# Performance work log

Measured on AMD Instinct MI355X. Metric: run time of the kernel, lower is better.

The kernel has to match this reference:

```python
import math
import jax
import jax.numpy as jnp
from jax import lax
import numpy as np

D_MODEL = 1024
BATCH = 4
SEQ = 4096
DEPTH = 2

GRID_W = 64
CTX_LEN = 256

N_BRANCH = 4
BRANCH_W = 256

S5_WIDTH = BRANCH_W
S5_GROUP = 16
S5_GROUPS = S5_WIDTH // S5_GROUP
S5_STATE = 64
S5_DT_MIN = 1e-3
S5_DT_MAX = 1e-1

HY_WIDTH = BRANCH_W
HY_ORDER = 2
HY_BANDS = 16
HY_EMB = 2 * HY_BANDS + 1
HY_FFN = 64
HY_SHORT = 3
HY_DECAY_TARGET = 1e-2
HY_FAST_DECAY_PCT = 0.3
HY_SLOW_DECAY_PCT = 1.5
HY_MIN_DECAY = math.log(HY_DECAY_TARGET) / HY_SLOW_DECAY_PCT
HY_MAX_DECAY = math.log(HY_DECAY_TARGET) / HY_FAST_DECAY_PCT

NA_HEADS = 4
NA_HEAD_DIM = BRANCH_W // NA_HEADS
NA_WIN_H = 8
NA_WIN_W = 16

SW_HEADS = 4
SW_KV_HEADS = 2
SW_HEAD_DIM = BRANCH_W // SW_HEADS
SW_WINDOW = 128
SW_BLOCK = 128

MLP_HIDDEN = 4 * D_MODEL
ROPE_BASE = 10000.0
LN_EPS = 1e-6
NEG_INF = -1e30
DEEPNORM_ALPHA = (2 * DEPTH) ** 0.25
DEEPNORM_BETA = (8 * DEPTH) ** -0.25

IN_WIDTHS = (S5_WIDTH, 3 * HY_WIDTH, 3 * BRANCH_W, (SW_HEADS + 2 * SW_KV_HEADS) * SW_HEAD_DIM, N_BRANCH * D_MODEL)
IN_TOTAL = sum(IN_WIDTHS)
IN_CUTS = tuple(int(v) for v in np.cumsum(IN_WIDTHS)[:-1])

F32 = jnp.float32


def _layernorm(x, gain=None, bias=None):
    xf = x.astype(F32)
    mu = jnp.mean(xf, axis=-1, keepdims=True)
    var = jnp.mean(jnp.square(xf - mu), axis=-1, keepdims=True)
    y = (xf - mu) * lax.rsqrt(var + LN_EPS)
    if gain is not None:
        y = y * gain.astype(F32) + bias.astype(F32)
    return y.astype(x.dtype)


def _modulate(x, shift, scale):
    return x * (1.0 + scale) + shift


def _softmax(s):
    return jax.nn.softmax(s.astype(F32), axis=-1)


def _axial_rope(n_tokens, head_dim):
    t = jnp.arange(n_tokens, dtype=jnp.int32)
    row = (t // GRID_W).astype(F32)
    col = (t % GRID_W).astype(F32)
    half = head_dim // 2
    inv = ROPE_BASE ** (-(jnp.arange(0, half, 2, dtype=F32) / half))
    ang = jnp.concatenate([row[:, None] * inv, col[:, None] * inv], axis=-1)
    return jnp.cos(ang), jnp.sin(ang)


def _apply_rope(x, cos, sin):
    xf = x.astype(F32)
    x1, x2 = jnp.split(xf, 2, axis=-1)
    c = cos[None, :, None, :]
    s = sin[None, :, None, :]
    return jnp.concatenate([x1 * c - x2 * s, x1 * s + x2 * c], axis=-1).astype(x.dtype)


def _s5_discretise(lam_re, lam_im, log_dt, b_re, b_im):
    lam_re = lam_re.astype(F32)
    lam_im = lam_im.astype(F32)
    dt = jnp.exp(log_dt.astype(F32))[:, None]
    mag = jnp.exp(lam_re * dt)
    a_re = mag * jnp.cos(lam_im * dt)
    a_im = mag * jnp.sin(lam_im * dt)
    den = lam_re ** 2 + lam_im ** 2
    f_re = ((a_re - 1.0) * lam_re + a_im * lam_im) / den
    f_im = (a_im * lam_re - (a_re - 1.0) * lam_im) / den
    b_re = b_re.astype(F32)
    b_im = b_im.astype(F32)
    bb_re = f_re[..., None] * b_re - f_im[..., None] * b_im
    bb_im = f_re[..., None] * b_im + f_im[..., None] * b_re
    return a_re, a_im, bb_re, bb_im


def _diag_scan(a_re, a_im, bu_re, bu_im, h0_re, h0_im, reverse):
    if reverse:
        bu_re = jnp.flip(bu_re, axis=1)
        bu_im = jnp.flip(bu_im, axis=1)
    bu_re = bu_re.at[:, 0].add(a_re * h0_re - a_im * h0_im)
    bu_im = bu_im.at[:, 0].add(a_re * h0_im + a_im * h0_re)
    ar = jnp.broadcast_to(a_re, bu_re.shape)
    ai = jnp.broadcast_to(a_im, bu_im.shape)

    def combine(e1, e2):
        a1r, a1i, b1r, b1i = e1
        a2r, a2i, b2r, b2i = e2
        return (a2r * a1r - a2i * a1i, a2r * a1i + a2i * a1r,
                a2r * b1r - a2i * b1i + b2r, a2r * b1i + a2i * b1r + b2i)

    _, _, h_re, h_im = lax.associative_scan(combine, (ar, ai, bu_re, bu_im), axis=1)
    if reverse:
        h_re = jnp.flip(h_re, axis=1)
        h_im = jnp.flip(h_im, axis=1)
    return h_re, h_im


def _s5_readout(h_re, h_im, c_re, c_im):
    b_, l_ = h_re.shape[:2]
    y = jnp.einsum('blgp,gnp->blgn', h_re, c_re) - jnp.einsum('blgp,gnp->blgn', h_im, c_im)
    return y.reshape(b_, l_, S5_WIDTH)


def _s5_glu(y, w_glu):
    g = jax.nn.gelu(y)
    return g * jax.nn.sigmoid(g @ w_glu.astype(F32))


def _s5_branch(u_lat, u_ctx, lam_re, lam_im, log_dt, b_re, b_im, c_re, c_im, d, w_glu, need_ctx_out):
    b_, n_lat, _ = u_lat.shape
    n_ctx = u_ctx.shape[1]
    ul = u_lat.astype(F32).reshape(b_, n_lat, S5_GROUPS, S5_GROUP)
    uc = u_ctx.astype(F32).reshape(b_, n_ctx, S5_GROUPS, S5_GROUP)
    zero = jnp.zeros((b_, S5_GROUPS, S5_STATE), F32)
    d = d.astype(F32)
    y_lat = d * u_lat.astype(F32)
    y_ctx = d * u_ctx.astype(F32) if need_ctx_out else None
    for direction in range(2):
        reverse = direction == 1
        a_re, a_im, bb_re, bb_im = _s5_discretise(lam_re[direction], lam_im[direction], log_dt[direction],
                                                  b_re[direction], b_im[direction])
        cr = c_re[direction].astype(F32)
        ci = c_im[direction].astype(F32)
        hc_re, hc_im = _diag_scan(a_re, a_im, jnp.einsum('blgn,gpn->blgp', uc, bb_re),
                                  jnp.einsum('blgn,gpn->blgp', uc, bb_im), zero, zero, reverse)
        end = 0 if reverse else n_ctx - 1
        hl_re, hl_im = _diag_scan(a_re, a_im, jnp.einsum('blgn,gpn->blgp', ul, bb_re),
                                  jnp.einsum('blgn,gpn->blgp', ul, bb_im), hc_re[:, end], hc_im[:, end], reverse)
        y_lat = y_lat + _s5_readout(hl_re, hl_im, cr, ci)
        if need_ctx_out:
            y_ctx = y_ctx + _s5_readout(hc_re, hc_im, cr, ci)
    out_lat = _s5_glu(y_lat, w_glu).astype(u_lat.dtype)
    out_ctx = _s5_glu(y_ctx, w_glu).astype(u_ctx.dtype) if need_ctx_out else None
    return out_lat, out_ctx


def _depthwise_conv(x, w, b):
    y = lax.conv_general_dilated(x, w.astype(x.dtype), window_strides=(1,), padding='SAME',
                                 dimension_numbers=('NWC', 'WIO', 'NWC'), feature_group_count=x.shape[-1])
    return y + b.astype(x.dtype)


def _hyena_filters(n_tokens, freq, w1, b1, w2, b2, w3):
    pos = jnp.arange(n_tokens, dtype=F32)[:, None]
    t = pos / max(n_tokens - 1, 1)
    bands = jnp.linspace(1e-4, HY_BANDS - 1, HY_BANDS, dtype=F32)[None]
    ang = 2.0 * math.pi * bands * pos / n_tokens
    feats = jnp.concatenate([t, jnp.cos(ang), -jnp.sin(ang)], axis=-1)
    freq = freq.astype(F32)
    h = jnp.sin(freq[0] * (feats @ w1.astype(F32) + b1.astype(F32)))
    h = jnp.sin(freq[1] * (h @ w2.astype(F32) + b2.astype(F32)))
    h = (h @ w3.astype(F32)).reshape(n_tokens, 2, HY_ORDER, HY_WIDTH)
    deltas = jnp.abs(jnp.linspace(HY_MIN_DECAY, HY_MAX_DECAY, HY_WIDTH, dtype=F32))
    return h * jnp.exp(-t[:, :, None, None] * deltas)


def _two_sided_fftconv(u, k_fwd, k_bwd):
    n = u.shape[1]
    k = jnp.concatenate([k_fwd, jnp.zeros_like(k_fwd[:1]), jnp.flip(k_bwd[1:], axis=0)], axis=0)
    k_f = jnp.fft.rfft(k, axis=0)
    u_f = jnp.fft.rfft(u.astype(F32), n=2 * n, axis=1)
    y = jnp.fft.irfft(u_f * k_f[None], n=2 * n, axis=1)[:, :n]
    return y.astype(u.dtype)


def _hyena_seq(z, conv_w, conv_b, freq, w1, b1, w2, b2, w3, bias):
    n = z.shape[1]
    z = _depthwise_conv(z, conv_w, conv_b)
    v, x1, x2 = jnp.split(z, 3, axis=-1)
    filt = _hyena_filters(n, freq, w1, b1, w2, b2, w3)
    for o, gate in enumerate((x1, x2)):
        v = gate * (_two_sided_fftconv(v, filt[:, 0, o], filt[:, 1, o]) + bias[o].astype(v.dtype) * v)
    return v


def _hyena_branch(z_lat, z_ctx, conv_w, conv_b, freq, w1, b1, w2, b2, w3, bias, need_ctx_out):
    out_lat = _hyena_seq(z_lat, conv_w, conv_b, freq, w1, b1, w2, b2, w3, bias)
    out_ctx = _hyena_seq(z_ctx, conv_w, conv_b, freq, w1, b1, w2, b2, w3, bias) if need_ctx_out else None
    return out_lat, out_ctx


def _ctx_attention(q, k, v, sink):
    b_, n, n_heads, dh = q.shape
    n_kv = k.shape[2]
    qg = q.reshape(b_, n, n_kv, n_heads // n_kv, dh)
    s = jnp.einsum('bqkgd,bckd->bkgqc', qg, k).astype(F32) * dh ** -0.5
    if sink is not None:
        s_sink = jnp.broadcast_to(sink.astype(F32).reshape(n_kv, n_heads // n_kv)[None, :, :, None, None],
                                  s.shape[:-1] + (1,))
        s = jnp.concatenate([s, s_sink], axis=-1)
    p = _softmax(s)[..., :n].astype(v.dtype)
    o = jnp.einsum('bkgqc,bckd->bqkgd', p, v)
    return o.reshape(b_, n, n_heads * dh)


def _neighbourhood_attention(q, k, v, k_ctx, v_ctx, rpb):
    b_, n, n_heads, dh = q.shape
    rows = n // GRID_W
    kh = min(NA_WIN_H, rows)
    scale = dh ** -0.5
    qg = q.reshape(b_, rows, GRID_W, n_heads, dh)
    kg = k.reshape(b_, rows, GRID_W, n_heads, dh)
    vg = v.reshape(b_, rows, GRID_W, n_heads, dh)
    r = jnp.arange(rows)
    row_idx = jnp.clip(r - kh // 2, 0, rows - kh)[:, None] + jnp.arange(kh)[None]
    kb = kg[:, row_idx]
    vb = vg[:, row_idx]
    col = jnp.arange(GRID_W)
    col_start = jnp.clip(col - NA_WIN_W // 2, 0, GRID_W - NA_WIN_W)
# ... rest of the reference not shown
```

## Files before the change

### kernel.hip

```cpp
#include <hip/hip_runtime.h>
#include <hip/hip_cooperative_groups.h>
#include <stdint.h>
#include <stdio.h>
namespace cg = cooperative_groups;

#ifndef SINGLE_LAUNCH
#define SINGLE_LAUNCH 1
#endif

#define DI __device__ __forceinline__
typedef unsigned short u16;
typedef __attribute__((ext_vector_type(8))) short bf16x8;
typedef __attribute__((ext_vector_type(4))) short bf16x4;
typedef __attribute__((ext_vector_type(16))) float f32x16;
typedef __attribute__((ext_vector_type(4))) unsigned u32x4;

constexpr int D = 1024, NBATCH = 4, SEQ = 4096, CTX = 256;
constexpr int NLAT = NBATCH * SEQ, NCTX = NBATCH * CTX, NROW = NLAT + NCTX;
constexpr int ZW = 1152, INTOT = 6400, TOKS = SEQ + CTX;
constexpr int NCHUNK = 68;
constexpr float LN_EPS = 1e-6f;
constexpr float ALPHA = 1.41421356237f;

constexpr size_t OFF_MOD = 0;
// ... 538 lines not shown
      const u16 *kb, *vb;
      pf(i + 1, kb, vb);
#pragma unroll
      for (int j = 0; j < 4; ++j) { gk[j] = *(const u32x4*)(kb + (size_t)(kr + 8 * j) * ZW + kc); gv[j] = *(const u32x4*)(vb + (size_t)(vr + 16 * j) * TOKS + vc); }
    }
    bf16x8 kf[4], vf[4];
#pragma unroll
    for (int ks = 0; ks < 4; ++ks) kf[ks] = *(const bf16x8*)(cur + r * AT_KLD + ks * 16 + h * 8);
#pragma unroll
    for (int s2 = 0; s2 < 2; ++s2) {
      union { uint2 u[2]; bf16x8 v; } va, vb2;
      const u16* v0 = cur + 32 * AT_KLD + r * AT_VLD + 16 * s2 + 4 * h;
      va.u[0] = *(const uint2*)(v0); va.u[1] = *(const uint2*)(v0 + 8);
      vb2.u[0] = *(const uint2*)(v0 + 32 * AT_VLD); vb2.u[1] = *(const uint2*)(v0 + 32 * AT_VLD + 8);
      vf[2 * s2] = va.v; vf[2 * s2 + 1] = vb2.v;
    }
    attn_compute(S, qf, kf, vf, [&](int e, float s) { return sf(i, e, s); });
    if (more) {
#pragma unroll
      for (int j = 0; j < 4; ++j) { *(u32x4*)(nxt + (kr + 8 * j) * AT_KLD + kc) = gk[j]; *(uint2*)(nxt + 32 * AT_KLD + (vr + 16 * j) * AT_VLD + vc) = make_uint2(gv[j][0], gv[j][1]); *(uint2*)(nxt + 32 * AT_KLD + (vr + 16 * j) * AT_VLD + vc + 4) = make_uint2(gv[j][2], gv[j][3]); }
    }
  }
}
DI void attn_finish(AttnSt& S, bool has_sink, float sink, u16* __restrict__ dst  ) {
  const int h = (tidx() & 63) >> 5;
  float l = S.l + __shfl_xor(S.l, 32);
  float scale;
  if (has_sink) { float mf = fmaxf(S.m, sink); float e = __expf(S.m - mf); l = l * e + __expf(sink - mf); scale = e / l; }
  else scale = 1.f / l;
#pragma unroll
  for (int g = 0; g < 4; ++g) {
    uint2 o;
    o.x = pack2(S.o0[4 * g] * scale, S.o0[4 * g + 1] * scale); o.y = pack2(S.o0[4 * g + 2] * scale, S.o0[4 * g + 3] * scale);
    *(uint2*)(dst + 8 * g + 4 * h) = o;
    o.x = pack2(S.o1[4 * g] * scale, S.o1[4 * g + 1] * scale); o.y = pack2(S.o1[4 * g + 2] * scale, S.o1[4 * g + 3] * scale);
    *(uint2*)(dst + 32 + 8 * g + 4 * h) = o;
  }
}
DI void load_q(bf16x8 (&qf)[4], const u16* __restrict__ qp) {
#pragma unroll
  for (int ks = 0; ks < 4; ++ks) qf[ks] = *(const bf16x8*)(qp + ks * 16);
}
DI void na_item(const Params& p, int l, int item, u16* lds) {
  const int lane = tidx() & 63, r = lane & 31, h = lane >> 5;
  const int half = item & 1, gr = (item >> 1) & 63, hd = (item >> 7) & 3, b = item >> 9;
  const u16* Z = (const u16*)(p.ws + OFF_ZMIX);
  const u16* vt_head = (const u16*)(p.ws + OFF_VTNA) + (size_t)(b * 256 + hd * 64) * TOKS;
  const int qc = half * 32 + r, qrow = b * 4096 + gr * 64 + qc;
  bf16x8 qf[4];
  load_q(qf, Z + (size_t)qrow * ZW + 256 + hd * 64 + h * 8);
  AttnSt S; attn_init(S);
  const int row0 = min(max(gr - 4, 0), 56);
  const int cs = min(max(qc - 8, 0), 48);
  const float* rpb = p.in[25] + (size_t)(l * 4 + hd) * 15 * 31 + (row0 - gr + 7) * 31 + 15 - qc;
  const u16* kcolb = Z + 512 + hd * 64;
  attn_run(S, qf, 24,
    [&](int i, const u16*& kb, const u16*& vb) {
      const int tok0 = i < 16 ? (row0 + (i >> 1)) * 64 + (i & 1) * 32 : 4096 + (i - 16) * 32;
      const int krow = i < 16 ? b * 4096 + tok0 : NLAT + b * 256 + (i - 16) * 32;
      kb = kcolb + (size_t)krow * ZW; vb = vt_head + tok0;
    },
    [&](int i, int e, float s) {
      if (i >= 16) return s;
      const int kc2 = (i & 1) * 32 + crow(e, h);
      const bool ok = kc2 >= cs && kc2 < cs + 16;
      return ok ? s + rpb[(i >> 1) * 31 + kc2] : -1e30f;
    }, lds);
  attn_finish(S, false, 0.f, (u16*)(p.ws + OFF_BR) + (size_t)qrow * D + 512 + hd * 64);
}
DI void sw_item(const Params& p, int l, int item, u16* lds) {
  const int lane = tidx() & 63, r = lane & 31, h = lane >> 5;
  const int qt = item & 127, qh = (item >> 7) & 3, b = item >> 9, kvh = qh >> 1;
  const u16* Z = (const u16*)(p.ws + OFF_ZMIX);
  const u16* vt_head = (const u16*)(p.ws + OFF_VTSW) + (size_t)(b * 128 + kvh * 64) * TOKS;
  const int qpos = qt * 32 + r, qrow = b * 4096 + qpos;
  bf16x8 qf[4];
  load_q(qf, Z + (size_t)qrow * ZW + 768 + qh * 64 + h * 8);
  AttnSt S; attn_init(S);
  const int kb_lo = max(qt - 4, 0), kb_hi = min(qt + 4, 127), nl = kb_hi - kb_lo + 1;
  const u16* kcolb = Z + 1024 + kvh * 64;
  attn_run(S, qf, nl + 8,
    [&](int i, const u16*& kb, const u16*& vb) {
      const int tok0 = i < nl ? (kb_lo + i) * 32 : 4096 + (i - nl) * 32;
      const int krow = i < nl ? b * 4096 + tok0 : NLAT + b * 256 + (i - nl) * 32;
      kb = kcolb + (size_t)krow * ZW; vb = vt_head + tok0;
    },
    [&](int i, int e, float s) {
      if (i >= nl) return s;
      const int d = (kb_lo + i) * 32 + crow(e, h) - qpos;
      return (d <= 128 && d >= -128) ? s : -1e30f;
    }, lds);
  attn_finish(S, true, p.in[26][l * 4 + qh], (u16*)(p.ws + OFF_BR) + (size_t)qrow * D + 768 + qh * 64);
}
DI void ctxattn_item(const Params& p, int l, int item, u16* lds) {
  const int lane = tidx() & 63, r = lane & 31, h = lane >> 5;
  const int qt = item & 7, hd = (item >> 3) & 3, b = (item >> 5) & 3, which = item >> 7;
  const u16* Z = (const u16*)(p.ws + OFF_ZMIX);
  const int qrow = NLAT + b * 256 + qt * 32 + r;
  const int kvh = hd >> 1;
  const int qcol = which == 0 ? 256 + hd * 64 : 768 + hd * 64, kcol = which == 0 ? 512 + hd * 64 : 1024 + kvh * 64;
  const u16* vt_head = which == 0 ? (const u16*)(p.ws + OFF_VTNA) + (size_t)(b * 256 + hd * 64) * TOKS
                                  : (const u16*)(p.ws + OFF_VTSW) + (size_t)(b * 128 + kvh * 64) * TOKS;
  bf16x8 qf[4];
  AttnSt S; attn_init(S);
  load_q(qf, Z + (size_t)qrow * ZW + qcol + h * 8);
  const u16* kcolb = Z + (size_t)(NLAT + b * 256) * ZW + kcol;
  attn_run(S, qf, 8,
    [&](int i, const u16*& kb, const u16*& vb) { kb = kcolb + (size_t)(i * 32) * ZW; vb = vt_head + 4096 + i * 32; },
    [&](int, int, float s) { return s; }, lds);
  attn_finish(S, which == 1, p.in[26][l * 4 + hd], (u16*)(p.ws + OFF_BR) + (size_t)qrow * D + (which == 0 ? 512 : 768) + hd * 64);
}

DI int s5_chunk_row0(int b, int cc) { return cc < 4 ? NLAT + b * 256 + cc * 64 : b * 4096 + (cc - 4) * 64; }
DI void s5_passA_item(const Params& p, int item, float* su  ) {
  const int lane = tidx() & 63;
  const int cc = item % NCHUNK; int t = item / NCHUNK; const int g = t & 15; t >>= 4; const int b = t & 3, dir = t >> 2;
  const u16* Z = (const u16*)(p.ws + OFF_ZMIX);
  const int row0 = s5_chunk_row0(b, cc);
  {
    const u16* src = Z + (size_t)(row0 + lane) * ZW + g * 16;
    uint4 q0 = *(const uint4*)src, q1 = *(const uint4*)(src + 8);
    unsigned uu[8] = {q0.x, q0.y, q0.z, q0.w, q1.x, q1.y, q1.z, q1.w};
#pragma unroll
    for (int j = 0; j < 8; ++j) { su[lane * 16 + 2 * j] = __uint_as_float(uu[j] << 16); su[lane * 16 + 2 * j + 1] = __uint_as_float(uu[j] & 0xffff0000u); }
  }
  __builtin_amdgcn_wave_barrier();
  __threadfence_block();
  const int si = (dir * 16 + g) * 64 + lane;
  const float* A = (const float*)(p.ws + OFF_S5A);
  const float are = A[si * 2], aim = A[si * 2 + 1];
  float bbr[16], bbi[16];
  {
    const float4* BB = (const float4*)((const float*)(p.ws + OFF_S5BB) + (size_t)si * 32);
#pragma unroll
    for (int j = 0; j < 8; ++j) { float4 q = BB[j]; bbr[2 * j] = q.x; bbi[2 * j] = q.y; bbr[2 * j + 1] = q.z; bbi[2 * j + 1] = q.w; }
  }
  float hr = 0.f, hi = 0.f;
  for (int i = 0; i < 64; ++i) {
    const int tt = dir ? 63 - i : i;
    float ur = 0.f, ui = 0.f;
#pragma unroll
    for (int q = 0; q < 4; ++q) {
      float4 u4 = *(const float4*)(su + tt * 16 + q * 4);
      ur += bbr[q * 4] * u4.x + bbr[q * 4 + 1] * u4.y + bbr[q * 4 + 2] * u4.z + bbr[q * 4 + 3] * u4.w;
      ui += bbi[q * 4] * u4.x + bbi[q * 4 + 1] * u4.y + bbi[q * 4 + 2] * u4.z + bbi[q * 4 + 3] * u4.w;
    }
    float nr = are * hr - aim * hi + ur, ni = are * hi + aim * hr + ui;
    hr = nr; hi = ni;
  }
  float* So = (float*)(p.ws + OFF_S5S) + ((((size_t)(dir * 4 + b) * NCHUNK + cc) * 16 + g) * 64 + lane) * 2;
  So[0] = hr; So[1] = hi;
  __builtin_amdgcn_wave_barrier();
}
DI void s5_passB_thread(const Params& p, int i) {
  const int pp = i & 63, g = (i >> 6) & 15, b = (i >> 10) & 3, dir = i >> 12;
  const float* A = (const float*)(p.ws + OFF_S5A);
  const int si = (dir * 16 + g) * 64 + pp;
  float ar = A[si * 2], ai = A[si * 2 + 1];
  for (int k = 0; k < 6; ++k) { float nr = ar * ar - ai * ai, ni = 2.f * ar * ai; ar = nr; ai = ni; }
  const float* S = (const float*)(p.ws + OFF_S5S);
  float hr = 0.f, hi = 0.f;
  asm volatile("" : "+v"(hr), "+v"(hi));
  for (int k0 = 0; k0 < NCHUNK; k0 += 17) {
    float2 sv[17];
#pragma unroll
    for (int j = 0; j < 17; ++j) {
      const int k = k0 + j;
      const int cc = dir == 0 ? k : (k < 4 ? 3 - k : NCHUNK + 3 - k);
      sv[j] = *(const float2*)(S + ((((size_t)(dir * 4 + b) * NCHUNK + cc) * 16 + g) * 64 + pp) * 2);
    }
#pragma unroll
    for (int j = 0; j < 17; ++j) {
      const int k = k0 + j;
      const int cc = dir == 0 ? k : (k < 4 ? 3 - k : NCHUNK + 3 - k);
      *(unsigned*)((u16*)(p.ws + OFF_HB) + ((size_t)g * NCOL + b * NCHUNK + cc) * 256 + dir * 128 + pp * 2) = pack2(hr, hi);
      float nr = ar * hr - ai * hi + sv[j].x, ni = ar * hi + ai * hr + sv[j].y;
      hr = nr; hi = ni;
    }
  }
}
DI void s5_passC_item(const Params& p, int l, int b, int g, int cc, char* smem) {
  const int tid = tidx();
  float* su = (float*)smem;
  float* ys = su + 1024;
  float* cre = ys + 1024;
  float* cim = cre + 2 * 16 * 65;
  float* hre = cim + 2 * 16 * 65;
  float* him = hre + 2 * 16 * 65;
  const u16* Z = (const u16*)(p.ws + OFF_ZMIX);
  const int row0 = s5_chunk_row0(b, cc);
  for (int e = tid; e < 1024; e += 256) { su[e] = bf2f(Z[(size_t)(row0 + (e >> 4)) * ZW + g * 16 + (e & 15)]); ys[e] = 0.f; }
  for (int e = tid; e < 2048; e += 256) {
    int dir = e >> 10, n = (e >> 6) & 15, pp = e & 63;
    size_t gi = ((((size_t)l * 2 + dir) * 16 + g) * 16 + n) * 64 + pp;
    cre[(dir * 16 + n) * 65 + pp] = p.in[12][gi];
    cim[(dir * 16 + n) * 65 + pp] = p.in[13][gi];
  }
  __syncthreads();
  float are = 0, aim = 0, hr = 0, hi = 0;
  float bbr[16], bbi[16];
  const int sdir = (tid >> 6) & 1, spp = tid & 63;
  if (tid < 128) {
    const int si = (sdir * 16 + g) * 64 + spp;
    const float* A = (const float*)(p.ws + OFF_S5A);
    are = A[si * 2]; aim = A[si * 2 + 1];
    const float4* BB = (const float4*)((const float*)(p.ws + OFF_S5BB) + (size_t)si * 32);
#pragma unroll
    for (int j = 0; j < 8; ++j) { float4 q = BB[j]; bbr[2 * j] = q.x; bbi[2 * j] = q.y; bbr[2 * j + 1] = q.z; bbi[2 * j + 1] = q.w; }
    const float* Hh = (const float*)(p.ws + OFF_S5H) + ((((size_t)(sdir * 4 + b) * NCHUNK + cc) * 16 + g) * 64 + spp) * 2;
    hr = Hh[0]; hi = Hh[1];
  } else {
#pragma unroll
    for (int j = 0; j < 16; ++j) { bbr[j] = 0.f; bbi[j] = 0.f; }
  }
  for (int sub = 0; sub < 4; ++sub) {
    if (tid < 128) {
      for (int i = 0; i < 16; ++i) {
        const int tt = sdir ? 63 - (sub * 16 + i) : sub * 16 + i;
        float ur = 0.f, ui = 0.f;
#pragma unroll
        for (int q = 0; q < 4; ++q) {
          float4 u4 = *(const float4*)(su + tt * 16 + q * 4);
          ur += bbr[q * 4] * u4.x + bbr[q * 4 + 1] * u4.y + bbr[q * 4 + 2] * u4.z + bbr[q * 4 + 3] * u4.w;
          ui += bbi[q * 4] * u4.x + bbi[q * 4 + 1] * u4.y + bbi[q * 4 + 2] * u4.z + bbi[q * 4 + 3] * u4.w;
        }
        float nr = are * hr - aim * hi + ur, ni = are * hi + aim * hr + ui;
        hr = nr; hi = ni;
        hre[(sdir * 16 + i) * 65 + spp] = hr;
        him[(sdir * 16 + i) * 65 + spp] = hi;
      }
    }
    __syncthreads();
    {
      const int dir = tid >> 7, i = (tid >> 3) & 15, n = tid & 7;
      const float* hrp = hre + (dir * 16 + i) * 65;
      const float* hip_ = him + (dir * 16 + i) * 65;
      const float* c0r = cre + (dir * 16 + n) * 65;
      const float* c0i = cim + (dir * 16 + n) * 65;
      const float* c1r = c0r + 8 * 65;
      const float* c1i = c0i + 8 * 65;
      float y0 = 0.f, y1 = 0.f;
#pragma unroll 8
      for (int pp = 0; pp < 64; ++pp) {
        float a = hrp[pp], bq = hip_[pp];
        y0 += c0r[pp] * a - c0i[pp] * bq;
        y1 += c1r[pp] * a - c1i[pp] * bq;
      }
      const int tt = dir ? 63 - (sub * 16 + i) : sub * 16 + i;
      ys[tt * 16 + n] += y0;
      ys[tt * 16 + n + 8] += y1;
    }
    __syncthreads();
  }
  const float* dd = p.in[14] + l * 256 + g * 16;
  u16* G = (u16*)(p.ws + OFF_S5G);
  for (int e = tid; e < 1024; e += 256) {
    int tt = e >> 4, n = e & 15;
    float y = ys[e] + dd[n] * su[e];
    G[(size_t)(row0 + tt) * 256 + g * 16 + n] = f2bf(gelu_tanh(y));
  }
  __syncthreads();
}


DI void s5_disc_compute(const Params& p, int l, int si  , float& lm, float& th, float& f_re, float& f_im) {
  const int dir = si >> 10, g = (si >> 6) & 15;
  const float lre = p.in[7][l * 2048 + si], lim = p.in[8][l * 2048 + si];
  const float dt = __expf(p.in[9][(l * 2 + dir) * 16 + g]);
  lm = lre * dt; th = lim * dt;
  float sn, cs; sincosf(th, &sn, &cs);
  const float em1 = expm1f(lm), mag = em1 + 1.f;
  const float a_im = mag * sn;
  const float sh = sinf(0.5f * th);
  const float are_m1 = em1 * cs - 2.f * sh * sh;
  const float den = lre * lre + lim * lim;
  f_re = (are_m1 * lre + a_im * lim) / den; f_im = (a_im * lre - are_m1 * lim) / den;
}
DI void s5_disc(const Params& p, int l, int si, float& lm, float& th, float& f_re, float& f_im) {
  const float4 v = *(const float4*)((const float*)(p.ws + OFF_S5D) + ((size_t)l * 2048 + si) * 4);
  lm = v.x; th = v.y; f_re = v.z; f_im = v.w;
}
DI void s5_cpow(float lm, float th, int k, float& re, float& im) {
  const float x = th * (float)k;
  const float sn = __sinf(x), cs = __cosf(x);
  const float mg = __expf(lm * (float)k);
  re = mg * cs; im = mg * sn;
}
DI void s5_k2_thread(const Params& p, int l, int idx) {
  const int tb = idx & 7, m = (idx >> 3) & 15, n = (idx >> 7) & 15, d = (idx >> 11) & 1, g = idx >> 12;
  float acc[8];
#pragma unroll
  for (int e = 0; e < 8; ++e) acc[e] = 0.f;
  float extra = 0.f;
  for (int pp = 0; pp < 64; ++pp) {
    const int si = (d * 16 + g) * 64 + pp;
    float lm, th, fr, fi; s5_disc(p, l, si, lm, th, fr, fi);
    const float br = p.in[10][((size_t)l * 2048 + si) * 16 + m], bi = p.in[11][((size_t)l * 2048 + si) * 16 + m];
    const float bbr = fr * br - fi * bi, bbi = fr * bi + fi * br;
    const size_t ci = ((((size_t)l * 2 + d) * 16 + g) * 16 + n) * 64 + pp;
    const float cr = p.in[12][ci], cim = p.in[13][ci];
    float wr = cr * bbr - cim * bbi, wi = cr * bbi + cim * bbr;
    float pr, pi; s5_cpow(lm, th, tb * 8, pr, pi);
    float ar, ai; s5_cpow(lm, th, 1, ar, ai);
    float xr = wr * pr - wi * pi, xi = wr * pi + wi * pr;
#pragma unroll
    for (int e = 0; e < 8; ++e) { acc[e] += xr; float nr = xr * ar - xi * ai, ni = xr * ai + xi * ar; xr = nr; xi = ni; }
    if (d == 0 && tb == 0) {
      const int s1 = (16 + g) * 64 + pp;
      float lm1, th1, fr1, fi1; s5_disc(p, l, s1, lm1, th1, fr1, fi1);
      const float br1 = p.in[10][((size_t)l * 2048 + s1) * 16 + m], bi1 = p.in[11][((size_t)l * 2048 + s1) * 16 + m];
      const float b1r = fr1 * br1 - fi1 * bi1, b1i = fr1 * bi1 + fi1 * br1;
      const size_t c1 = ((((size_t)l * 2 + 1) * 16 + g) * 16 + n) * 64 + pp;
      extra += p.in[12][c1] * b1r - p.in[13][c1] * b1i;
    }
  }
  u16* K2 = (u16*)(p.ws + OFF_K2) + (size_t)g * 127 * 256 + n * 16 + m;
  if (d == 0 && tb == 0) acc[0] += extra + (n == m ? p.in[14][l * 256 + g * 16 + n] : 0.f);
#pragma unroll
  for (int e = 0; e < 8; ++e) {
    const int k = tb * 8 + e;
    if (d == 0) K2[(size_t)(63 + k) * 256] = f2bf(acc[e]);
    else if (k > 0) K2[(size_t)(63 - k) * 256] = f2bf(acc[e]);
  }
}
DI void s5_pe_thread(const Params& p, int l, int idx) {
  const int sx = idx & 63, pp = (idx >> 6) & 63, d = (idx >> 12) & 1, g = idx >> 13;
  const int si = (d * 16 + g) * 64 + pp;
  float lm, th, fr, fi; s5_disc(p, l, si, lm, th, fr, fi);
  float qr, qi; s5_cpow(lm, th, d == 0 ? 63 - sx : sx, qr, qi);
  u16* P0 = (u16*)(p.ws + OFF_PT) + ((size_t)g * 256 + d * 128 + pp * 2) * 1024 + sx * 16;
  const float* bre = p.in[10] + ((size_t)l * 2048 + si) * 16;
  const float* bim = p.in[11] + ((size_t)l * 2048 + si) * 16;
  unsigned pr_[8], pi_[8];
#pragma unroll
  for (int m2 = 0; m2 < 8; ++m2) {
    float vr[2], vi[2];
#pragma unroll
    for (int q = 0; q < 2; ++q) {
      const float br = bre[2 * m2 + q], bi = bim[2 * m2 + q];
      const float bbr = fr * br - fi * bi, bbi = fr * bi + fi * br;
      vr[q] = qr * bbr - qi * bbi; vi[q] = qr * bbi + qi * bbr;
    }
    pr_[m2] = pack2(vr[0], vr[1]); pi_[m2] = pack2(vi[0], vi[1]);
  }
  *(uint4*)(P0) = make_uint4(pr_[0], pr_[1], pr_[2], pr_[3]); *(uint4*)(P0 + 8) = make_uint4(pr_[4], pr_[5], pr_[6], pr_[7]);
  *(uint4*)(P0 + 1024) = make_uint4(pi_[0], pi_[1], pi_[2], pi_[3]); *(uint4*)(P0 + 1024 + 8) = make_uint4(pi_[4], pi_[5], pi_[6], pi_[7]);
  float er, ei; s5_cpow(lm, th, d == 0 ? sx + 1 : 64 - sx, er, ei);
  u16* E0 = (u16*)(p.ws + OFF_ET) + ((size_t)g * 1024 + sx * 16) * 256 + d * 128 + pp * 2;
#pragma unroll
  for (int n = 0; n < 16; ++n) {
    const size_t ci = ((((size_t)l * 2 + d) * 16 + g) * 16 + n) * 64 + pp;
    const float cr = p.in[12][ci], cim = p.in[13][ci];
    *(unsigned*)(E0 + (size_t)n * 256) = pack2(cr * er - cim * ei, -(cr * ei + cim * er));
  }
}
DI int s5_col_row0(int col) { const int b = col / NCHUNK, cc = col - b * NCHUNK; return cc < 4 ? NLAT + b * 256 + cc * 64 : b * 4096 + (cc - 4) * 64; }
struct S5UFn {
  const u16* base[2];
  DI S5UFn(const Params& p, int g, int n0) {
    const int tid = tidx(), lrow = tid >> 3, lch = tid & 7;
#pragma unroll
    for (int i = 0; i < 2; ++i) {
      const int col = min(n0 + lrow + 32 * i, NCOL - 1);
      base[i] = (const u16*)(p.ws + OFF_ZMIX) + (size_t)(s5_col_row0(col) + (lch >> 1)) * ZW + g * 16 + (lch & 1) * 8;
    }
  }
  DI const u16* operator()(int i, int kt) const { return base[i] + (size_t)kt * 4 * ZW; }
};
DI void s5_state_tile(const Params& p, int g, int mt, int nt, char* smem) {
  const int tid = tidx(), lane = tid & 63, w = tid >> 6, r = lane & 31, h = lane >> 5, lrow = tid >> 3, lch = tid & 7;
  const int m0 = mt * 128, n0 = nt * 64;
  f32x16 acc[2][1]; zero_acc<1>(acc);
  const u16* ga = (const u16*)(p.ws + OFF_PT) + ((size_t)g * 256 + m0 + lrow) * 1024 + lch * 8;
  S5UFn fb(p, g, n0);
  gemm_acc_f<1>([=](int i, int kt) { return ga + (size_t)i * 32 * 1024 + kt * 64; }, fb, 16, acc, (u16*)smem);
  float* S = (float*)(p.ws + OFF_S5S);
  const int col = n0 + (w & 1) * 32 + r;
  if (col < NCOL) {
#pragma unroll
    for (int a = 0; a < 2; ++a)
#pragma unroll
      for (int i = 0; i < 16; ++i) {
        const int dpr = m0 + (w >> 1) * 64 + a * 32 + crow(i, h);
        S[(((size_t)(dpr >> 7) * NCOL + col) * 16 + g) * 128 + (dpr & 127)] = acc[a][0][i];
      }
  }
}
DI void s5_out_tile(const Params& p, int g, int mt, int nt, char* smem) {
  const int tid = tidx(), lane = tid & 63, w = tid >> 6, r = lane & 31, h = lane >> 5, lrow = tid >> 3, lch = tid & 7;
  const int m0 = mt * 128, n0 = nt * 64;
  f32x16 acc[2][1]; zero_acc<1>(acc);
  S5UFn fb(p, g, n0);
  {
    const u16* k2 = (const u16*)(p.ws + OFF_K2) + (size_t)g * 127 * 256 + (lch & 1) * 8;
    const int rr = m0 + lrow, t0 = rr >> 4, n = rr & 15;
    const u16* ka = k2 + ((size_t)(t0 - (lch >> 1) + 63) * 16 + n) * 16;
    gemm_acc_f<1>([=](int i, int kt) { return ka + (ptrdiff_t)(2 * i - 4 * kt) * 256; }, fb, 16, acc, (u16*)smem);
  }
  {
    const u16* ga = (const u16*)(p.ws + OFF_ET) + ((size_t)g * 1024 + m0 + lrow) * 256 + lch * 8;
    const u16* hb = (const u16*)(p.ws + OFF_HB) + (size_t)g * NCOL * 256 + lch * 8;
    const int c0 = min(n0 + lrow, NCOL - 1), c1 = min(n0 + lrow + 32, NCOL - 1);
    const u16* gb0 = hb + (size_t)c0 * 256;
    const u16* gb1 = hb + (size_t)c1 * 256;
    gemm_acc_f<1>([=](int i, int kt) { return ga + (size_t)i * 32 * 256 + kt * 64; },
                  [=](int i, int kt) { return (i == 0 ? gb0 : gb1) + kt * 64; }, 4, acc, (u16*)smem);
  }
  const int col = n0 + (w & 1) * 32 + r;
  if (col < NCOL) {
    u16* G = (u16*)(p.ws + OFF_S5G) + (size_t)s5_col_row0(col) * 256 + g * 16;
#pragma unroll
    for (int a = 0; a < 2; ++a)
#pragma unroll
      for (int q = 0; q < 4; ++q) {
        const int tn = m0 + (w >> 1) * 64 + a * 32 + 8 * q + 4 * h;
        uint2 o;
        o.x = pack2(gelu_tanh(acc[a][0][4 * q]), gelu_tanh(acc[a][0][4 * q + 1]));
        o.y = pack2(gelu_tanh(acc[a][0][4 * q + 2]), gelu_tanh(acc[a][0][4 * q + 3]));
        *(uint2*)(G + (size_t)(tn >> 4) * 256 + (tn & 15)) = o;
      }
  }
}

constexpr int HY_E = 0, HY_O = 16384 + 64, HY_U = 32896;
DI void hyena_mfma_item(const Params& p, int l, int order, int c, int half, char* smem) {
  const int tid = tidx(), lane = tid & 63, w = tid >> 6, r = lane & 31, h = lane >> 5;
  {
    const u16* FR = (const u16*)(p.ws + OFF_FILTR) + ((size_t)order * 256 + c) * 8192;
#pragma unroll
    for (int ci = tid; ci < 1024; ci += 256) {
      uint4 q = *(const uint4*)(FR + ci * 8);
      unsigned nx = ci < 1023 ? *(const unsigned*)(FR + ci * 8 + 8) : 0u;
      *(uint4*)(smem + HY_E + ci * 16) = q;
      uint4 o; o.x = (q.x >> 16) | (q.y << 16); o.y = (q.y >> 16) | (q.z << 16); o.z = (q.z >> 16) | (q.w << 16); o.w = (q.w >> 16) | (nx << 16);
      *(uint4*)(smem + HY_O + ci * 16) = o;
    }
  }
  {
    unsigned zz = 0;
    asm volatile("" : "+v"(zz));
    for (int e = tid; e < 448; e += 256) {
      int J = e >> 3; int Jb = J < 28 ? J : J + 256;
      *(uint4*)(smem + HY_U + Jb * 128 + (e & 7) * 16) = make_uint4(zz, zz, zz, zz);
    }
  }
  const float* cw = p.in[16] + (size_t)l * 3 * 768;
  const float* cb = p.in[17] + (size_t)l * 768;
  {
    const float w0 = cw[c], w1 = cw[768 + c], w2 = cw[1536 + c], wb = cb[c];
#pragma unroll
    for (int e = tid; e < 2048; e += 256) {
      const int b = e >> 9, ch = e & 511, t0 = ch * 8;
      uint4 val;
      if (order == 0) {
        const u16* src = (const u16*)(p.ws + OFF_HYT) + ((size_t)(b * 768 + c)) * TOKS;
        uint4 q = *(const uint4*)(src + t0);
        float z[10];
        z[0] = t0 > 0 ? bf2f(src[t0 - 1]) : 0.f;
        z[9] = t0 + 8 < 4096 ? bf2f(src[t0 + 8]) : 0.f;
        unsigned uu[4] = {q.x, q.y, q.z, q.w};
#pragma unroll
        for (int k = 0; k < 4; ++k) { z[1 + 2 * k] = __uint_as_float(uu[k] << 16); z[2 + 2 * k] = __uint_as_float(uu[k] & 0xffff0000u); }
        float u[8];
#pragma unroll
        for (int k = 0; k < 8; ++k) u[k] = w0 * z[k] + w1 * z[k + 1] + w2 * z[k + 2] + wb;
        val.x = pack2(u[0], u[1]); val.y = pack2(u[2], u[3]); val.z = pack2(u[4], u[5]); val.w = pack2(u[6], u[7]);
      } else {
        val = *(const uint4*)((const u16*)(p.ws + OFF_HYV1) + ((size_t)(b * 256 + c)) * TOKS + t0);
      }
      const int J = ((ch >> 3) + 7) * 4 + b, q8 = ch & 7;
      *(uint4*)(smem + HY_U + J * 128 + ((q8 ^ ((J >> 1) & 7)) << 4)) = val;
    }
  }
  __syncthreads();
  const int i0 = half * 32 + w * 8, il = r >> 2, bt = r & 3;
  f32x16 acc0, acc1;
#pragma unroll
  for (int i = 0; i < 16; ++i) { acc0[i] = 0.f; acc1[i] = 0.f; }
  const int fbase = ((r & 1) ? HY_E + ((4095 - r) >> 1) * 4 : HY_O + ((4094 - r) >> 1) * 4) + h * 16;
  for (int d = i0 - 63; d <= i0 + 7; ++d) {
    const int J = (i0 + il - d + 7) * 4 + bt;
    const char* ub = smem + HY_U + J * 128;
    const int key = (J >> 1) & 7;
    const char* fb = smem + fbase - 128 * d;
    bf16x8 fr[6];
#pragma unroll
    for (int k = 0; k < 6; ++k) {
      const unsigned* q = (const unsigned*)(fb - 32 * (k - 3));
      union { unsigned u[4]; bf16x8 v; } t;
      t.u[0] = q[0]; t.u[1] = q[1]; t.u[2] = q[2]; t.u[3] = q[3];
      fr[k] = t.v;
    }
#pragma unroll
    for (int ks = 0; ks < 4; ++ks) {
      bf16x8 bf = *(const bf16x8*)(ub + (((2 * ks + h) ^ key) << 4));
      acc0 = MFMA32(fr[3 - ks], bf, acc0);
      acc1 = MFMA32(fr[5 - ks], bf, acc1);
    }
  }
  const int gc = (order + 1) * 256 + c;
  const float g0 = cw[gc], g1 = cw[768 + gc], g2 = cw[1536 + gc], gb = cb[gc];
  const u16* zs = (const u16*)(p.ws + OFF_HYT) + ((size_t)(bt * 768 + gc)) * TOKS;
  u16* dst = (u16*)(p.ws + (order == 0 ? OFF_HYV1 : OFF_HYO)) + ((size_t)(bt * 256 + c)) * TOKS;
#pragma unroll
  for (int m = 0; m < 2; ++m)
#pragma unroll
    for (int g = 0; g < 4; ++g) {
      const int t = 64 * (i0 + il) + 32 * m + 8 * g + 4 * h;
      uint2 q = *(const uint2*)(zs + t);
// ... 58 lines not shown
    *(unsigned*)(BR + (size_t)(rowb + tk) * D + 256 + ct * 64 + c2) = v;
  }
  __syncthreads();
}


template <int NI, class EPI>
DI void for_acc(f32x16 (&acc)[2][NI], int m0, int n0, EPI epi) {
  const int lane = tidx() & 63, w = tidx() >> 6, r = lane & 31, h = lane >> 5;
#pragma unroll
  for (int mi = 0; mi < 2; ++mi)
#pragma unroll
    for (int ni = 0; ni < NI; ++ni)
#pragma unroll
      for (int i = 0; i < 16; ++i) epi(m0 + (w >> 1) * 64 + mi * 32 + crow(i, h), n0 + (w & 1) * 32 * NI + ni * 32 + r, acc[mi][ni][i]);
}
template <int NI>
DI void wout_tile(const Params& p, int l, int m0, int n0, char* smem) {
  f32x16 acc[2][NI]; zero_acc<NI>(acc);
  gemm_acc<NI>((const u16*)(p.ws + OFF_MERGED) + (size_t)m0 * D, D, (const u16*)(p.ws + OFF_WO) + (size_t)n0 * D, D, 1024, acc, (u16*)smem);
  const float* gav = modp(p, l, bidx_of_row(m0), 2);
  float* xo = xrow(p, m0);
  const float* xi = xin_row(p, l, m0);
  for_acc<NI>(acc, 0, n0, [&](int row, int col, float v) {
    xo[(size_t)row * D + col] = ALPHA * xi[(size_t)row * D + col] + gav[col] * v;
  });
}
template <int NI>
DI void mlp2_tile(const Params& p, int l, int m0, int n0, char* smem) {
  f32x16 acc[2][NI]; zero_acc<NI>(acc);
  gemm_acc<NI>((const u16*)(p.ws + OFF_HID) + (size_t)m0 * 4096, 4096, (const u16*)(p.ws + OFF_W2) + (size_t)n0 * 4096, 4096, 4096, acc, (u16*)smem);
  const float* gmv = modp(p, l, bidx_of_row(m0), 5);
  float* xo = xrow(p, m0);
  for_acc<NI>(acc, 0, n0, [&](int row, int col, float v) {
    float* xp = xo + (size_t)row * D + col;
    *xp = ALPHA * (*xp) + gmv[col] * v;
  });
}
template <int NI>
DI void merge_tile(const Params& p, int m0, int n0, char* smem) {
  const u16* H = (const u16*)(p.ws + OFF_H);
  const u16* BR = (const u16*)(p.ws + OFF_BR);
  const u16* WG = (const u16*)(p.ws + OFF_WIN) + (size_t)2304 * D;
  const u16* WB = (const u16*)(p.ws + OFF_WBR);
  u16* M = (u16*)(p.ws + OFF_MERGED);
  unsigned amp[2][NI][8];
#pragma unroll
  for (int a = 0; a < 2; ++a)
#pragma unroll
    for (int b2 = 0; b2 < NI; ++b2)
#pragma unroll
      for (int i = 0; i < 8; ++i) amp[a][b2][i] = 0u;
  for (int nb = 0; nb < 4; ++nb) {
    f32x16 ag[2][NI]; zero_acc<NI>(ag);
    gemm_acc<NI>(H + (size_t)m0 * D, D, WG + (size_t)(nb * 1024 + n0) * D, D, 1024, ag, (u16*)smem);
    unsigned sg[2][NI][8];
#pragma unroll
    for (int a = 0; a < 2; ++a)
#pragma unroll
      for (int b2 = 0; b2 < NI; ++b2)
#pragma unroll
        for (int i = 0; i < 8; ++i) sg[a][b2][i] = pack2(sigmoidf_(ag[a][b2][2 * i]), sigmoidf_(ag[a][b2][2 * i + 1]));
    zero_acc<NI>(ag);
    {
      const int lrow = tidx() >> 3, lch = tidx() & 7;
      const u16* ga = BR + (size_t)(m0 + lrow) * D + nb * 256 + lch * 8;
      const u16* gb = WB + (size_t)(nb * 1024 + n0 + lrow) * 256 + lch * 8;
      gemm_acc_f1<NI>([=](int i, int kt) { return ga + (size_t)i * 32 * D + kt * 64; },
                      [=](int i, int kt) { return gb + (size_t)i * 32 * 256 + kt * 64; }, 4, ag, (u16*)smem);
    }
#pragma unroll
    for (int a = 0; a < 2; ++a)
#pragma unroll
      for (int b2 = 0; b2 < NI; ++b2)
#pragma unroll
        for (int i = 0; i < 8; ++i) {
          const float lo = __uint_as_float(amp[a][b2][i] << 16) + __uint_as_float(sg[a][b2][i] << 16) * ag[a][b2][2 * i];
          const float hi2 = __uint_as_float(amp[a][b2][i] & 0xffff0000u) + __uint_as_float(sg[a][b2][i] & 0xffff0000u) * ag[a][b2][2 * i + 1];
          amp[a][b2][i] = pack2(lo, hi2);
        }
  }
  const int lane = tidx() & 63, w = tidx() >> 6, r = lane & 31, h = lane >> 5;
#pragma unroll
  for (int a = 0; a < 2; ++a)
#pragma unroll
    for (int b2 = 0; b2 < NI; ++b2)
#pragma unroll
      for (int i = 0; i < 8; ++i) {
        const int col = n0 + (w & 1) * 32 * NI + b2 * 32 + r;
        const int row0_ = m0 + (w >> 1) * 64 + a * 32;
        M[(size_t)(row0_ + crow(2 * i, h)) * D + col] = (u16)(amp[a][b2][i] & 0xffffu);
        M[(size_t)(row0_ + crow(2 * i + 1, h)) * D + col] = (u16)(amp[a][b2][i] >> 16);
      }
}
template <class F2, class F1>
DI void n1024_items(bool last, F2 full, F1 half) {
  const int nhalf = last ? 0 : 128;
  const bool swz = gridDim.x == 512;
  for (int it = blockIdx.x; it < 1024 + nhalf; it += gridDim.x) {
    const bool isfull = it < 1024;
    const int b = it & 511, x = b & 7, j = b >> 3;
    int m, n;
    if (swz) { m = isfull ? ((it >> 9) * 8 + x) * 8 + (j >> 3) : 128 + x; n = isfull ? (j & 7) : j; }
    else { m = isfull ? (it >> 3) : 128 + ((it - 1024) >> 4); n = isfull ? (it & 7) : ((it - 1024) & 15); }
    if (isfull) full(m * 128, n * 128); else half(m * 128, n * 64);
  }
}

DI void run_phase(const Params& p0, int ph, char* smem) {
  Params p = p0;
  {
    size_t z = 0;
    asm volatile("" : "+s"(z));
#pragma unroll
    for (int i = 0; i < 35; ++i) p.in[i] = p0.in[i] + z;
    p.out = p0.out + z;
    p.ws = p0.ws + z;
  }
  const int tid = tidx(), w = tid >> 6;
  if (ph == 0) { phase_mod(p, smem); phase_prep(p, 0, smem, true, false, false); return; }
  const int l = (ph - 1) / 12, k = (ph - 1) % 12;
  const bool last = (l == 1);
  const int mtiles = last ? 128 : 136;
  switch (k) {
    case 0: phase_prep(p, l, smem, l != 0, l == 0, true); break;
    case 1: phase_inproj(p, l, smem); break;
    case 2: {
      for (int it = blockIdx.x; it < 160; it += gridDim.x) s5_state_tile(p, it / 10, (it % 10) / 5, it % 5, smem);
      {
        const int nHy = 512 + (last ? 0 : 1024);
        for (int it = blockIdx.x; it < nHy; it += gridDim.x) {
          const int it2 = nHy - 1 - it;
          if (it2 < 512) hyena_mfma_item(p, l, 0, it2 >> 1, it2 & 1, smem);
          else hyena_ctx_item(p, l, 0, (it2 - 512) >> 8, (it2 - 512) & 255, smem);
        }
      }
      const int nCA = last ? 0 : 256, u = blockIdx.x * 4 + w, nslots = gridDim.x * 4;
      for (int it = u; it < 4096; it += nslots) {
        if (it < 2048) na_item(p, l, it, (u16*)smem + w * 2 * AT_BUF);
        else sw_item(p, l, it - 2048, (u16*)smem + w * 2 * AT_BUF);
      }
      for (int c = nslots - 1 - u; c < nCA; c += nslots) ctxattn_item(p, l, c, (u16*)smem + w * 2 * AT_BUF);
    } break;
    case 3: {
      for (int i = blockIdx.x * 256 + tid; i < 8192; i += gridDim.x * 256) s5_passB_thread(p, i);
      const int nHy = 512 + (last ? 0 : 1024);
      for (int it = blockIdx.x; it < nHy; it += gridDim.x) {
        const int it2 = nHy - 1 - it;
        if (it2 < 512) hyena_mfma_item(p, l, 1, it2 >> 1, it2 & 1, smem);
        else hyena_ctx_item(p, l, 1, (it2 - 512) >> 8, (it2 - 512) & 255, smem);
      }
    } break;
    case 4: {
      for (int it = blockIdx.x; it < 640; it += gridDim.x) s5_out_tile(p, it / 40, (it % 40) / 5, it % 5, smem);
      const int ntt = last ? 64 : 68;
      for (int it = blockIdx.x; it < 16 * ntt; it += gridDim.x) {
        const int it2 = 16 * ntt - 1 - it;
        hyena_transpose_item(p, (it2 / ntt) >> 2, (it2 / ntt) & 3, it2 % ntt, smem);
      }
    } break;
    case 5: {
      const u16* G = (const u16*)(p.ws + OFF_S5G);
      u16* BR = (u16*)(p.ws + OFF_BR);
      for (int tile = blockIdx.x; tile < mtiles * 2; tile += gridDim.x) {
        const int m0 = (tile >> 1) * 128, n0 = (tile & 1) * 128;
        f32x16 acc[2][2]; zero_acc<2>(acc);
        gemm_acc<2>(G + (size_t)m0 * 256, 256, (const u16*)(p.ws + OFF_WGLU) + (size_t)n0 * 256, 256, 256, acc, (u16*)smem);
        FOR_ACC(acc, m0, n0, { float gg = bf2f(G[(size_t)row * 256 + col]); BR[(size_t)row * D + col] = f2bf(gg * sigmoidf_(v)); })
      }
    } break;
    case 6:
      n1024_items(last, [&](int m0, int n0) { merge_tile<2>(p, m0, n0, smem); }, [&](int m0, int n0) { merge_tile<1>(p, m0, n0, smem); });
      break;
    case 7:
      n1024_items(last, [&](int m0, int n0) { wout_tile<2>(p, l, m0, n0, smem); }, [&](int m0, int n0) { wout_tile<1>(p, l, m0, n0, smem); });
      break;
    case 8: {
      const int nrows = mtiles * 128, rs = gridDim.x * 4;
      float v[16], vn[16];
      int r = blockIdx.x * 4 + w;
      if (r < nrows) ln_load(xrow(p, r), vn);
      for (; r < nrows; r += rs) {
#pragma unroll
        for (int i = 0; i < 16; ++i) v[i] = vn[i];
        if (r + rs < nrows) ln_load(xrow(p, r + rs), vn);
        float* xr = xrow(p, r);
        ln_norm(v);
        ln_affine(v, p.in[29] + l * D, p.in[30] + l * D);
        ln_store_f32(v, xr);
        ln_norm(v);
        int bi = bidx_of_row(r);
        ln_store_mod(v, modp(p, l, bi, 3), modp(p, l, bi, 4), (u16*)(p.ws + OFF_H) + (size_t)r * D);
      }
    } break;
    case 9: {
      const u16* H = (const u16*)(p.ws + OFF_H);
      u16* HID = (u16*)(p.ws + OFF_HID);
      for (int tile = blockIdx.x; tile < mtiles * 32; tile += gridDim.x) {
        const int m0 = (tile >> 5) * 128, n0 = (tile & 31) * 128;
        f32x16 acc[2][2]; zero_acc<2>(acc);
        gemm_acc<2>(H + (size_t)m0 * D, D, (const u16*)(p.ws + OFF_W1) + (size_t)n0 * D, D, 1024, acc, (u16*)smem);
        {
          const int lane = tid & 63, r = lane & 31, h = lane >> 5;
          u16* slice = (u16*)smem + w * (64 * 72);
#pragma unroll
          for (int mi = 0; mi < 2; ++mi)
#pragma unroll
            for (int ni = 0; ni < 2; ++ni)
#pragma unroll
              for (int i = 0; i < 16; i += 2) {
                const float q0 = fmaxf(acc[mi][ni][i], 0.f), q1 = fmaxf(acc[mi][ni][i + 1], 0.f);
                const unsigned pk = pack2(q0 * q0, q1 * q1);
                slice[(mi * 32 + crow(i, h)) * 72 + ni * 32 + r] = (u16)(pk & 0xffffu);
                slice[(mi * 32 + crow(i + 1, h)) * 72 + ni * 32 + r] = (u16)(pk >> 16);
              }
          u16* hbase = HID + (size_t)(m0 + (w >> 1) * 64) * 4096 + n0 + (w & 1) * 64;
#pragma unroll
          for (int j = 0; j < 8; ++j) {
            const int row = (lane >> 3) + 8 * j, ch = (lane & 7) * 8;
            *(uint4*)(hbase + (size_t)row * 4096 + ch) = *(const uint4*)(slice + row * 72 + ch);
          }
          __syncthreads();
        }
      }
    } break;
    case 10:
      n1024_items(last, [&](int m0, int n0) { mlp2_tile<2>(p, l, m0, n0, smem); }, [&](int m0, int n0) { mlp2_tile<1>(p, l, m0, n0, smem); });
      break;
    case 11: {
      const int nrows = mtiles * 128, rs = gridDim.x * 4;
      float v[16], vn[16];
      int r = blockIdx.x * 4 + w;
      if (r < nrows) ln_load(xrow(p, r), vn);
      for (; r < nrows; r += rs) {
#pragma unroll
        for (int i = 0; i < 16; ++i) v[i] = vn[i];
        if (r + rs < nrows) ln_load(xrow(p, r + rs), vn);
        float* xr = xrow(p, r);
        ln_norm(v);
        ln_affine(v, p.in[33] + l * D, p.in[34] + l * D);
        ln_store_f32(v, xr);
        if (!last) {
          ln_norm(v);
          int bi = bidx_of_row(r);
          ln_store_mod(v, modp(p, l + 1, bi, 0), modp(p, l + 1, bi, 1), (u16*)(p.ws + OFF_H) + (size_t)r * D);
        }
      }
    } break;
  }
}


#define XB_TMO      128
#define XB_XCNT(j)  (256  + 64 * (j))
#define XB_XSUB(j)  (1280 + 64 * (j))
#define XB_XGEN(j)  (2304 + 64 * (j))
#define XB_TOP      3328
#define XB_TOPGEN   3392
#define XCD_BAR_WORDS 3456
#define XB_SPIN_CAP (1u << 22)
#define LAS __attribute__((address_space(3)))
DI unsigned xb_ld(unsigned* p) { return __hip_atomic_load(p, __ATOMIC_RELAXED, __HIP_MEMORY_SCOPE_AGENT); }
DI unsigned xb_add(unsigned* p, unsigned v) { return __hip_atomic_fetch_add(p, v, __ATOMIC_RELAXED, __HIP_MEMORY_SCOPE_AGENT); }
DI unsigned xb_xcc_id() { return (unsigned)__builtin_amdgcn_s_getreg((3 << 11) | 20) & 0xFu; }
#define XB_SPIN(cond, bar) do { unsigned _sp = 0; while (cond) { __builtin_amdgcn_s_sleep(1); \
    if ((++_sp & 255u) == 0u) { if (xb_ld(&(bar)[XB_TMO])) break; if (_sp > XB_SPIN_CAP) { atomicAdd(&(bar)[XB_TMO], 1u); break; } } } } while (0)
struct XcdBarrier { unsigned* bar; unsigned x; volatile LAS unsigned* st; };
DI XcdBarrier xcd_barrier_post(unsigned* bar, volatile LAS unsigned* st) {
  XcdBarrier b; b.bar = bar; b.x = xb_xcc_id(); b.st = st;
  if (threadIdx.x == 0) (void)xb_add(&bar[XB_XCNT(b.x)], 1u);
  return b;
}
DI void xcd_barrier_complete(unsigned* bar, unsigned x, unsigned& nloc, unsigned& nx) {
  const unsigned G = gridDim.x * gridDim.y * gridDim.z;
  unsigned sum, cnt, mine, sp = 0u;
  for (;;) {
    sum = 0u; cnt = 0u; mine = 0u;
#pragma unroll
    for (unsigned j = 0; j < 16; ++j) { const unsigned c = xb_ld(&bar[XB_XCNT(j)]); sum += c; cnt += (c > 0u) ? 1u : 0u; mine = (j == x) ? c : mine; }
    if (sum == G) break;
    __builtin_amdgcn_s_sleep(1);
    if ((++sp & 255u) == 0u) { if (xb_ld(&bar[XB_TMO])) break; if (sp > XB_SPIN_CAP) { atomicAdd(&bar[XB_TMO], 1u); break; } }
  }
  nloc = mine > 0u ? mine : 1u; nx = cnt > 0u ? cnt : 1u;
}
DI void xcd_barrier(const XcdBarrier& b) {
  asm volatile("s_waitcnt vmcnt(0)" ::: "memory");
  __syncthreads();
  if (threadIdx.x == 0) {
    unsigned* bar = b.bar;
    __builtin_amdgcn_s_waitcnt(0);
    unsigned nloc = b.st[0], nx = b.st[1];
    if (nloc == 0u) { xcd_barrier_complete(bar, b.x, nloc, nx); b.st[0] = nloc; b.st[1] = nx; }
    const unsigned old = xb_add(&bar[XB_XSUB(b.x)], 1u);
    const unsigned gen = old / nloc;
    if (old + 1u == (gen + 1u) * nloc) {
      __builtin_amdgcn_fence(__ATOMIC_RELEASE, "agent");
      asm volatile("s_waitcnt vmcnt(0)" ::: "memory");
      const unsigned og = xb_add(&bar[XB_TOP], 1u);
      const unsigned tg = og / nx;
      if (og + 1u == (tg + 1u) * nx) xb_add(&bar[XB_TOPGEN], 1u);
      else XB_SPIN(xb_ld(&bar[XB_TOPGEN]) == tg, bar);
      __builtin_amdgcn_fence(__ATOMIC_ACQUIRE, "agent");
      xb_add(&bar[XB_XGEN(b.x)], 1u);
      asm volatile("s_waitcnt vmcnt(0)" ::: "memory");
    } else {
      XB_SPIN(xb_ld(&bar[XB_XGEN(b.x)]) == gen, bar);
      __builtin_amdgcn_fence(__ATOMIC_ACQUIRE, "agent");
      asm volatile("s_waitcnt vmcnt(0)" ::: "memory");
    }
  }
  __syncthreads();
}

constexpr int NPHASE = 25;

__global__ void __launch_bounds__(256, 2) fwd_kernel(Params p) {
  extern __shared__ __attribute__((aligned(16))) char smem[];
  __shared__ uint4 xb_words;
  cg::grid_group grid = cg::this_grid();
  if (p.ph_lo > 1000) grid.sync();
  if (threadIdx.x == 0) xb_words = make_uint4(0u, 0u, 0u, 0u);
  __syncthreads();
  XcdBarrier xb = xcd_barrier_post((unsigned*)(p.ws + OFF_BAR), (volatile LAS unsigned*)&xb_words);
  for (int ph = p.ph_lo; ph < p.ph_hi; ++ph) {
    run_phase(p, ph, smem);
    if (ph + 1 < p.ph_hi) xcd_barrier(xb);
  }
}

extern "C" void kernel_launch(void* const* d_in, const int* in_sizes, int n_in, void* d_out, int out_size, void* d_ws, size_t ws_size,
                              hipStream_t stream) {
  static int grid_blocks = 0;
  if (!grid_blocks) {
    int dev = 0, cus = 0, per_cu = 0;
    hipGetDevice(&dev);
    hipDeviceGetAttribute(&cus, hipDeviceAttributeMultiprocessorCount, dev);
    hipFuncSetAttribute((const void*)fwd_kernel, hipFuncAttributeMaxDynamicSharedMemorySize, SMEM_BYTES);
    hipOccupancyMaxActiveBlocksPerMultiprocessor(&per_cu, (const void*)fwd_kernel, 256, SMEM_BYTES);
    if (per_cu < 1) per_cu = 1;
    if (per_cu > 2) per_cu = 2;
    grid_blocks = cus * per_cu;
    if (ws_size < OFF_END) fprintf(stderr, "kernel_launch: workspace too small: %zu < %zu\n", ws_size, (size_t)OFF_END);
  }
  Params p{};
  for (int i = 0; i < 35; ++i) p.in[i] = (const float*)d_in[i];
  p.out = (float*)d_out;
  p.ws = (char*)d_ws;
#if SINGLE_LAUNCH
  hipMemsetAsync((char*)d_ws + OFF_BAR, 0, XCD_BAR_WORDS * sizeof(unsigned), stream);
  p.ph_lo = 0; p.ph_hi = NPHASE;
  void* args[] = {&p};
  hipError_t e = hipLaunchCooperativeKernel((const void*)fwd_kernel, dim3(grid_blocks), dim3(256), args, SMEM_BYTES, stream);
  if (e != hipSuccess) fprintf(stderr, "cooperative launch failed: %s (grid %d)\n", hipGetErrorString(e), grid_blocks);
#else
  for (int ph = 0; ph < NPHASE; ++ph) {
    p.ph_lo = ph; p.ph_hi = ph + 1;
    hipLaunchKernelGGL(fwd_kernel, dim3(grid_blocks), dim3(256), SMEM_BYTES, stream, p);
  }
#endif
}
```

Measured before the change: 2.990 ms.

## Reorder S5 chunk columns latent-first, skip context S5 output tiles on last layer

Remaps the S5 chunk-column layout so latent chunks occupy the first 256 columns and context chunks the trailing 16, updating pass B indexing and the row lookup. Stage 4 then runs only four of five N-tiles on the last layer, where context output is not needed. The MLP1 epilogue swaps the LDS-staged coalesced store for the direct per-element FOR_ACC store, which makes global writes scattered and uncoalesced.

```diff
diff --git a/kernel.hip b/kernel.hip
--- a/kernel.hip
+++ b/kernel.hip
@@ -714,6 +714,7 @@
   So[0] = hr; So[1] = hi;
   __builtin_amdgcn_wave_barrier();
 }
+DI int s5_colmap(int b, int cc) { return cc >= 4 ? b * 64 + (cc - 4) : 256 + b * 4 + cc; }
 DI void s5_passB_thread(const Params& p, int i) {
   const int pp = i & 63, g = (i >> 6) & 15, b = (i >> 10) & 3, dir = i >> 12;
   const float* A = (const float*)(p.ws + OFF_S5A);
@@ -729,13 +730,13 @@
     for (int j = 0; j < 17; ++j) {
       const int k = k0 + j;
       const int cc = dir == 0 ? k : (k < 4 ? 3 - k : NCHUNK + 3 - k);
-      sv[j] = *(const float2*)(S + ((((size_t)(dir * 4 + b) * NCHUNK + cc) * 16 + g) * 64 + pp) * 2);
+      sv[j] = *(const float2*)(S + ((((size_t)dir * NCOL + s5_colmap(b, cc)) * 16 + g) * 64 + pp) * 2);
     }
 #pragma unroll
     for (int j = 0; j < 17; ++j) {
       const int k = k0 + j;
       const int cc = dir == 0 ? k : (k < 4 ? 3 - k : NCHUNK + 3 - k);
-      *(unsigned*)((u16*)(p.ws + OFF_HB) + ((size_t)g * NCOL + b * NCHUNK + cc) * 256 + dir * 128 + pp * 2) = pack2(hr, hi);
+      *(unsigned*)((u16*)(p.ws + OFF_HB) + ((size_t)g * NCOL + s5_colmap(b, cc)) * 256 + dir * 128 + pp * 2) = pack2(hr, hi);
       float nr = ar * hr - ai * hi + sv[j].x, ni = ar * hi + ai * hr + sv[j].y;
       hr = nr; hi = ni;
     }
@@ -916,7 +917,7 @@
     *(unsigned*)(E0 + (size_t)n * 256) = pack2(cr * er - cim * ei, -(cr * ei + cim * er));
   }
 }
-DI int s5_col_row0(int col) { const int b = col / NCHUNK, cc = col - b * NCHUNK; return cc < 4 ? NLAT + b * 256 + cc * 64 : b * 4096 + (cc - 4) * 64; }
+DI int s5_col_row0(int col) { return col < 256 ? (col >> 6) * 4096 + (col & 63) * 64 : NLAT + ((col - 256) >> 2) * 256 + ((col - 256) & 3) * 64; }
 struct S5UFn {
   const u16* base[2];
   DI S5UFn(const Params& p, int g, int n0) {
@@ -1281,7 +1282,8 @@
       }
     } break;
     case 4: {
-      for (int it = blockIdx.x; it < 640; it += gridDim.x) s5_out_tile(p, it / 40, (it % 40) / 5, it % 5, smem);
+      const int nnt = last ? 4 : 5, per_g = 8 * nnt;
+      for (int it = blockIdx.x; it < 16 * per_g; it += gridDim.x) s5_out_tile(p, it / per_g, (it % per_g) / nnt, it % nnt, smem);
       const int ntt = last ? 64 : 68;
       for (int it = blockIdx.x; it < 16 * ntt; it += gridDim.x) {
         const int it2 = 16 * ntt - 1 - it;
@@ -1329,28 +1331,7 @@
         const int m0 = (tile >> 5) * 128, n0 = (tile & 31) * 128;
         f32x16 acc[2][2]; zero_acc<2>(acc);
         gemm_acc<2>(H + (size_t)m0 * D, D, (const u16*)(p.ws + OFF_W1) + (size_t)n0 * D, D, 1024, acc, (u16*)smem);
-        {
-          const int lane = tid & 63, r = lane & 31, h = lane >> 5;
-          u16* slice = (u16*)smem + w * (64 * 72);
-#pragma unroll
-          for (int mi = 0; mi < 2; ++mi)
-#pragma unroll
-            for (int ni = 0; ni < 2; ++ni)
-#pragma unroll
-              for (int i = 0; i < 16; i += 2) {
-                const float q0 = fmaxf(acc[mi][ni][i], 0.f), q1 = fmaxf(acc[mi][ni][i + 1], 0.f);
-                const unsigned pk = pack2(q0 * q0, q1 * q1);
-                slice[(mi * 32 + crow(i, h)) * 72 + ni * 32 + r] = (u16)(pk & 0xffffu);
-                slice[(mi * 32 + crow(i + 1, h)) * 72 + ni * 32 + r] = (u16)(pk >> 16);
-              }
-          u16* hbase = HID + (size_t)(m0 + (w >> 1) * 64) * 4096 + n0 + (w & 1) * 64;
-#pragma unroll
-          for (int j = 0; j < 8; ++j) {
-            const int row = (lane >> 3) + 8 * j, ch = (lane & 7) * 8;
-            *(uint4*)(hbase + (size_t)row * 4096 + ch) = *(const uint4*)(slice + row * 72 + ch);
-          }
-          __syncthreads();
-        }
+        FOR_ACC(acc, m0, n0, { float rl = fmaxf(v, 0.f); HID[(size_t)row * 4096 + col] = f2bf(rl * rl); })
       }
     } break;
     case 10:
```

Measured after the change: 2.964 ms. About the same (-0.9%).
